# Performance work log

Measured on AMD Instinct MI355X. Metric: run time of the kernel, lower is better.

The kernel has to match this reference:

```python
"""Hybrid bidirectional encoder trunk: DEPTH layers of parallel head groups.

Each layer: x -> RMSNorm -> ONE combined input projection whose columns are
partitioned into two head groups that read the same normalised input:
  group A (1024 wide, 8 heads x 128): 2-D neighbourhood attention over the
    (ROWS x GRID_W) token grid, window min(8, ROWS) x 16 clamped at borders,
    learned per-head relative-position bias over the 2-D offset, QK-norm.
  group B (1024 wide, 8 query heads / 2 kv heads x 128): windowed GQA with
    +-128 token band, rotary (theta 1e4, full head dim), QK-norm and a learned
    per-head sink logit, computed in banded 128-query blocks.
Group outputs are RMS-normalised per group, concatenated, and sent through ONE
output projection into the residual stream. Then RMSNorm -> gated ConvFFN
(up-projection, centred depthwise conv width 3 over positions, SiLU gate,
down-projection) -> residual.

Inputs: x (BATCH, SEQ, D_MODEL) float32, positions (SEQ,) int32, per-layer
weights stacked on a leading DEPTH axis. Output: (BATCH, SEQ, D_MODEL).
"""
import math
import jax, jax.numpy as jnp
from jax import lax
import numpy as np

D_MODEL = 2048
BATCH = 1
SEQ = 8192
DEPTH = 4

HEAD_DIM = 128
GRID_W = 64
NA_HEADS = 8
NA_WIDTH = NA_HEADS * HEAD_DIM
NA_WIN_R = 8
NA_WIN_C = 16
WA_HEADS = 8
WA_KV_HEADS = 2
WA_WIDTH = WA_HEADS * HEAD_DIM
WA_KV_WIDTH = WA_KV_HEADS * HEAD_DIM
WA_WINDOW = 128
WA_BLOCK = 128
MIX_WIDTH = NA_WIDTH + WA_WIDTH
PROJ_SPLITS = (NA_WIDTH, NA_WIDTH, NA_WIDTH, WA_WIDTH, WA_KV_WIDTH, WA_KV_WIDTH)
PROJ_WIDTH = sum(PROJ_SPLITS)
D_FF = 5632
CONV_W = 3
ROPE_THETA = 10000.0
EPS = 1e-6
NEG = -1e30


def rms_norm(x, g):
    xf = x.astype(jnp.float32)
    y = xf * lax.rsqrt(jnp.mean(xf * xf, axis=-1, keepdims=True) + EPS)
    return (y * g.astype(jnp.float32)).astype(x.dtype)


def rope(x, positions):
    d = x.shape[-1]
    inv = ROPE_THETA ** (-jnp.arange(0, d, 2, dtype=jnp.float32) / d)
    ang = positions.astype(jnp.float32)[:, None] * inv[None, :]
    cos = jnp.cos(ang)[None, :, None, :]
    sin = jnp.sin(ang)[None, :, None, :]
    xf = x.astype(jnp.float32)
    x1, x2 = xf[..., : d // 2], xf[..., d // 2:]
    out = jnp.concatenate([x1 * cos - x2 * sin, x2 * cos + x1 * sin], axis=-1)
    return out.astype(x.dtype)


def neighborhood_attention(q, k, v, rpb):
    """q,k,v: (B, S, H, D); rpb: (H, 2*NA_WIN_R-1, 2*NA_WIN_C-1)."""
    b, s, h, d = q.shape
    rows = s // GRID_W
    wr = min(NA_WIN_R, rows)
    wc = NA_WIN_C
    qg = q.reshape(b, rows, GRID_W, h, d)
    kg = k.reshape(b, rows, GRID_W, h, d)
    vg = v.reshape(b, rows, GRID_W, h, d)
    r = jnp.arange(rows)
    row_start = jnp.clip(r - wr // 2, 0, rows - wr)
    row_idx = row_start[:, None] + jnp.arange(wr)[None, :]
    k_rows = kg[:, row_idx]
    v_rows = vg[:, row_idx]
    c = jnp.arange(GRID_W)
    col_start = jnp.clip(c - wc // 2, 0, GRID_W - wc)
    col_mask = (c[None, :] >= col_start[:, None]) & (c[None, :] < col_start[:, None] + wc)
    dr = row_idx - r[:, None] + (NA_WIN_R - 1)
    dc = jnp.clip(c[None, :] - c[:, None], -(wc - 1), wc - 1) + (NA_WIN_C - 1)
    bias = rpb[:, dr]
    bias = bias[:, :, :, dc]
    bias = jnp.transpose(bias, (0, 1, 3, 2, 4)).astype(jnp.float32)
    scale = 1.0 / math.sqrt(d)
    sc = jnp.einsum('brqhd,brwkhd->bhrqwk', qg, k_rows).astype(jnp.float32) * scale
    sc = sc + bias[None]
    sc = jnp.where(col_mask[:, None, :], sc, NEG)
    shp = sc.shape
    p = jax.nn.softmax(sc.reshape(shp[:-2] + (wr * GRID_W,)), axis=-1).reshape(shp)
    out = jnp.einsum('bhrqwk,brwkhd->brqhd', p.astype(v.dtype), v_rows)
    return out.reshape(b, s, h * d)


def windowed_gqa_sink(q, k, v, sink):
    """q: (B, S, HQ, D); k,v: (B, S, HKV, D); sink: (HQ,)."""
    b, s, hq, d = q.shape
    hkv = k.shape[2]
    g = hq // hkv
    nb = s // WA_BLOCK
    qb = q.reshape(b, nb, WA_BLOCK, hkv, g, d)
    pad = ((0, 0), (WA_BLOCK, WA_BLOCK), (0, 0), (0, 0))
    kp = jnp.pad(k, pad).reshape(b, nb + 2, WA_BLOCK, hkv, d)
    vp = jnp.pad(v, pad).reshape(b, nb + 2, WA_BLOCK, hkv, d)
    kw = jnp.concatenate([kp[:, :-2], kp[:, 1:-1], kp[:, 2:]], axis=2)
    vw = jnp.concatenate([vp[:, :-2], vp[:, 1:-1], vp[:, 2:]], axis=2)
    blk = jnp.arange(nb)[:, None]
    qpos = blk * WA_BLOCK + jnp.arange(WA_BLOCK)[None, :]
    kpos = (blk - 1) * WA_BLOCK + jnp.arange(3 * WA_BLOCK)[None, :]
    diff = kpos[:, None, :] - qpos[:, :, None]
    valid = (jnp.abs(diff) <= WA_WINDOW) & (kpos[:, None, :] >= 0) & (kpos[:, None, :] < s)
    scale = 1.0 / math.sqrt(d)
    sc = jnp.einsum('bnqhgd,bnkhd->bhgnqk', qb, kw).astype(jnp.float32) * scale
    sc = jnp.where(valid, sc, NEG)
    sink_l = sink.astype(jnp.float32).reshape(hkv, g)[None, :, :, None, None, None]
    m = jnp.maximum(jnp.max(sc, axis=-1, keepdims=True), sink_l)
    e = jnp.exp(sc - m)
    p = e / (jnp.sum(e, axis=-1, keepdims=True) + jnp.exp(sink_l - m))
    out = jnp.einsum('bhgnqk,bnkhd->bnqhgd', p.astype(v.dtype), vw)
    return out.reshape(b, s, hq * d)


def depthwise_conv(u, w, bias):
    up = jnp.pad(u, ((0, 0), (1, 1), (0, 0)))
    return up[:, :-2] * w[0] + up[:, 1:-1] * w[1] + up[:, 2:] * w[2] + bias


def setup_inputs(seed: int = 0) -> dict:
    key = jax.random.key(seed)
    ks = jax.random.split(key, 20)
    f32 = jnp.float32
    nrm = lambda k, shp, sc: jax.random.normal(k, shp, f32) * sc
    centre = jnp.zeros((CONV_W, 1), f32).at[CONV_W // 2].set(1.0)
    return {
        "x": nrm(ks[0], (BATCH, SEQ, D_MODEL), 1.0),
        "positions": jnp.arange(SEQ, dtype=jnp.int32),
        "ln1_g": 1.0 + nrm(ks[1], (DEPTH, D_MODEL), 0.02),
        "w_in": nrm(ks[2], (DEPTH, D_MODEL, PROJ_WIDTH), D_MODEL ** -0.5),
        "qn_a": 1.0 + nrm(ks[3], (DEPTH, HEAD_DIM), 0.02),
        "kn_a": 1.0 + nrm(ks[4], (DEPTH, HEAD_DIM), 0.02),
        "rpb": nrm(ks[5], (DEPTH, NA_HEADS, 2 * NA_WIN_R - 1, 2 * NA_WIN_C - 1), 0.1),
        "qn_b": 1.0 + nrm(ks[6], (DEPTH, HEAD_DIM), 0.02),
        "kn_b": 1.0 + nrm(ks[7], (DEPTH, HEAD_DIM), 0.02),
        "sink": nrm(ks[8], (DEPTH, WA_HEADS), 0.5),
        "on_a": 1.0 + nrm(ks[9], (DEPTH, NA_WIDTH), 0.02),
        "on_b": 1.0 + nrm(ks[10], (DEPTH, WA_WIDTH), 0.02),
        "w_out": nrm(ks[11], (DEPTH, MIX_WIDTH, D_MODEL), 0.5 * MIX_WIDTH ** -0.5),
        "ln2_g": 1.0 + nrm(ks[12], (DEPTH, D_MODEL), 0.02),
        "w_up": nrm(ks[13], (DEPTH, D_MODEL, 2 * D_FF), D_MODEL ** -0.5),
        "conv_w": centre[None] + nrm(ks[14], (DEPTH, CONV_W, 2 * D_FF), 0.3),
        "conv_b": nrm(ks[15], (DEPTH, 2 * D_FF), 0.01),
        "w_down": nrm(ks[16], (DEPTH, D_FF, D_MODEL), 0.5 * D_FF ** -0.5),
    }


def reference(x, positions, ln1_g, w_in, qn_a, kn_a, rpb, qn_b, kn_b, sink,
              on_a, on_b, w_out, ln2_g, w_up, conv_w, conv_b, w_down):
    b, s, _ = x.shape
    cuts = list(np.cumsum(PROJ_SPLITS)[:-1])
    for l in range(DEPTH):
        h = rms_norm(x, ln1_g[l])
        proj = h @ w_in[l]
        qa, ka, va, qb, kb, vb = jnp.split(proj, cuts, axis=-1)
        qa = rms_norm(qa.reshape(b, s, NA_HEADS, HEAD_DIM), qn_a[l])
        ka = rms_norm(ka.reshape(b, s, NA_HEADS, HEAD_DIM), kn_a[l])
        va = va.reshape(b, s, NA_HEADS, HEAD_DIM)
        oa = neighborhood_attention(qa, ka, va, rpb[l])
        qb = rope(rms_norm(qb.reshape(b, s, WA_HEADS, HEAD_DIM), qn_b[l]), positions)
        kb = rope(rms_norm(kb.reshape(b, s, WA_KV_HEADS, HEAD_DIM), kn_b[l]), positions)
        vb = vb.reshape(b, s, WA_KV_HEADS, HEAD_DIM)
        ob = windowed_gqa_sink(qb, kb, vb, sink[l])
        o = jnp.concatenate([rms_norm(oa, on_a[l]), rms_norm(ob, on_b[l])], axis=-1)
        x = x + o @ w_out[l]
        h2 = rms_norm(x, ln2_g[l])
        u = depthwise_conv(h2 @ w_up[l], conv_w[l], conv_b[l])
        gate, up = u[..., :D_FF], u[..., D_FF:]
        x = x + (jax.nn.silu(gate) * up) @ w_down[l]
    return x
```

## Files before the change

kernel.hip:

```cpp
#include <hip/hip_runtime.h>
#include <hip/hip_cooperative_groups.h>
#include <cstdio>
#include <cstdint>
namespace cg = cooperative_groups;

#define LAS __attribute__((address_space(3)))
typedef unsigned short bf16_t;
typedef short bf16x8 __attribute__((ext_vector_type(8)));
typedef float f32x4 __attribute__((ext_vector_type(4)));
typedef float f32x16 __attribute__((ext_vector_type(16)));
typedef unsigned u32x4 __attribute__((ext_vector_type(4)));
typedef unsigned u32x2 __attribute__((ext_vector_type(2)));

constexpr int S = 8192, D = 2048, DEPTH = 4, PW = 4608, DFF = 5632, UW = 2 * DFF;
constexpr float EPS = 1e-6f;
constexpr float LOG2E = 1.4426950408889634f;
constexpr float QSCALE = 0.08838834764831845f * LOG2E;
constexpr int NWAVES = 8, NTHREADS = 512;
#ifndef PG8_SP2
#define PG8_SP2 1
#endif
constexpr int LDS_BYTES = 149504 + 256;
constexpr int LDS_CTL = 149504;

// ... 66 lines not shown
    asm volatile("s_waitcnt lgkmcnt(0)" ::: "memory"); __builtin_amdgcn_s_barrier(); asm volatile("" ::: "memory");
    const int blk = 4 * wc + fq, p0 = 8 * blk;
    f32x4 wv[2]; float invf[4];
#pragma unroll
    for (int n = 0; n < 2; ++n) wv[n] = ROPE ? *(const f32x4*)(nw + 64 * n + 4 * blk) : *(const f32x4*)(nw + p0 + 4 * n);
#pragma unroll
    for (int j = 0; j < 4; ++j) invf[j] = __builtin_amdgcn_exp2f(-(float)(4 * blk + j) * (2.0f / 128.0f) * 13.287712379549449f);
    const float qs = isq ? QSCALE : 1.0f;
#pragma unroll
    for (int ai = 0; ai < 2; ++ai)
#pragma unroll
        for (int m = 0; m < 4; ++m) {
            asm volatile("" ::: "memory");
            const int rl = ai * HALF + wr * 64 + m * 16 + fr, row = pm * BM + rl;
            const float rs = rstab[rl] * qs;
            f32x4 cs, sn;
            if (ROPE) {
                const float pos = (float)positions[row];
#pragma unroll
                for (int j = 0; j < 4; ++j) { const float ang = pos * invf[j]; double rev = (double)ang * 0.15915494309189535; rev -= __builtin_rint(rev); const float rf = (float)rev;
                    cs[j] = __builtin_amdgcn_cosf(rf); sn[j] = __builtin_amdgcn_sinf(rf); }
            }
            const int kblk = 8 * pm + 4 * ai + 2 * wr + (m >> 1), tl = 16 * (m & 1) + fr;
#pragma unroll
            for (int bj = 0; bj < 2; ++bj) {
                const f32x4 part = *(const LAS f32x4*)(P + (rl * 2 + bj) * 4);
                const float hr = __builtin_amdgcn_rsqf(((part[0] + part[1]) + (part[2] + part[3])) * (1.0f / 128.0f) + EPS) * rs;
                f32x4 y0 = acc[ai][bj][m][0] * hr * wv[0], y1 = acc[ai][bj][m][1] * hr * wv[1];
                if (ROPE) { const f32x4 o0 = y0 * cs - y1 * sn, o1 = y1 * cs + y0 * sn; y0 = o0; y1 = o1; }
                u32x4 w; w.x = cvt_pk_bf16(y0[0], y0[1]); w.y = cvt_pk_bf16(y0[2], y0[3]); w.z = cvt_pk_bf16(y1[0], y1[1]); w.w = cvt_pk_bf16(y1[2], y1[3]);
                bf16_t* qa_ = proj + (size_t)row * PW + pn * BM + bj * HALF + p0;
                bf16_t* ka_ = K2 + ((size_t)(((kh0 + bj) * 256 + kblk) * 8 + (blk >> 1)) * 64 + (blk & 1) * 32 + tl) * 8;
                *(u32x4*)(isk ? ka_ : qa_) = w;
            }
        }
}
__device__ __forceinline__ void v_epi(const f32x4 (&acc)[2][2][4][2], int pm, int wr, int wc, int fr, int fq, const LAS float* rstab, int vh0, bf16_t* V2, LAS bf16_t* T) {
    const int ln = (fq << 4) | fr, dl = ln & 31, hi2 = ln >> 5;
    LAS bf16_t* wp = T + fr * 40 + 8 * fq;
    const LAS bf16_t* rp = T + (4 * hi2) * 40 + dl;
#pragma unroll
    for (int ai = 0; ai < 2; ++ai)
#pragma unroll
        for (int m = 0; m < 4; ++m) {
            const int rl = ai * HALF + wr * 64 + m * 16 + fr;
            const float rs = rstab[rl];
            const int kblk = 8 * pm + 4 * ai + 2 * wr + (m >> 1);
#pragma unroll
            for (int bj = 0; bj < 2; ++bj) {
                const f32x4 v0 = acc[ai][bj][m][0] * rs, v1 = acc[ai][bj][m][1] * rs;
                u32x4 w; w.x = cvt_pk_bf16(v0[0], v0[1]); w.y = cvt_pk_bf16(v0[2], v0[3]); w.z = cvt_pk_bf16(v1[0], v1[1]); w.w = cvt_pk_bf16(v1[2], v1[3]);
                *(LAS u32x4*)wp = w;
                asm volatile("s_waitcnt lgkmcnt(0)" ::: "memory");
                u32x4 o;
                o.x = (unsigned)rp[0 * 40] | ((unsigned)rp[1 * 40] << 16); o.y = (unsigned)rp[2 * 40] | ((unsigned)rp[3 * 40] << 16);
                o.z = (unsigned)rp[8 * 40] | ((unsigned)rp[9 * 40] << 16); o.w = (unsigned)rp[10 * 40] | ((unsigned)rp[11 * 40] << 16);
                asm volatile("s_waitcnt lgkmcnt(0)" ::: "memory");
                *(u32x4*)(V2 + ((size_t)((((vh0 + bj) * 256 + kblk) * 4 + wc) * 2 + (m & 1)) * 64 + ln) * 8) = o;
            }
        }
}

template <bool F32OUT>
__device__ __forceinline__ void res_epi(const f32x4 (&acc)[2][2][4][2], int pm, int pn, int wr, int wc, int fr, int fq, bf16_t* xb, float* xout, float* ssq_next) {
    const int row0 = pm * BM + wr * 64 + fr, col0 = pn * BM + wc * 32 + 8 * fq, ln = (fq << 4) | fr;
#pragma unroll
    for (int ai = 0; ai < 2; ++ai) {
#pragma unroll
        for (int m = 0; m < 4; ++m) {
            const int row = row0 + ai * HALF + m * 16;
            const size_t off = (size_t)row * D + col0;
            u32x4 r[2];
#pragma unroll
            for (int bj = 0; bj < 2; ++bj) r[bj] = *(const u32x4*)(xb + off + bj * HALF);
            float s = 0.f;
#pragma unroll
            for (int bj = 0; bj < 2; ++bj) {
                f32x4 v0 = acc[ai][bj][m][0], v1 = acc[ai][bj][m][1];
                v0[0] += bflo(r[bj].x); v0[1] += bfhi(r[bj].x); v0[2] += bflo(r[bj].y); v0[3] += bfhi(r[bj].y);
                v1[0] += bflo(r[bj].z); v1[1] += bfhi(r[bj].z); v1[2] += bflo(r[bj].w); v1[3] += bfhi(r[bj].w);
                if (F32OUT) { *(f32x4*)(xout + off + bj * HALF) = v0; *(f32x4*)(xout + off + bj * HALF + 4) = v1; }
                s += ((v0[0] * v0[0] + v0[1] * v0[1]) + (v0[2] * v0[2] + v0[3] * v0[3])) + ((v1[0] * v1[0] + v1[1] * v1[1]) + (v1[2] * v1[2] + v1[3] * v1[3]));
                u32x4 w; w.x = cvt_pk_bf16(v0[0], v0[1]); w.y = cvt_pk_bf16(v0[2], v0[3]); w.z = cvt_pk_bf16(v1[0], v1[1]); w.w = cvt_pk_bf16(v1[2], v1[3]);
                *(u32x4*)(xb + off + bj * HALF) = w;
            }
            s += shfl_xor_l(s, 16, ln); s += shfl_xor_l(s, 32, ln);
            ssq_next[(size_t)row * 32 + pn * 4 + wc] = s;
            if (m & 1) asm volatile("" ::: "memory");
        }
    }
}

struct Epi {
    int mode;
    bf16_t* O; int ldc; const float* ssq;
    const float* xin; float* xout; bf16_t* xb; float* ssq_next;
    bf16_t* K2; bf16_t* V2; const int* positions; const float* nqa; const float* nka; const float* nqb; const float* nkb;
    const float* cw; const float* cbv; float* Ub;
    __device__ __forceinline__ void operator()(const f32x4 (&acc)[2][2][4][2], const Unit& u, int wr, int wc, int fr, int fq, const LAS float* rstab, LAS float* X, const LAS float* wtab) const {
        const int row0 = u.pm * BM + wr * 64 + fr;
        if (mode == 2) {
            const int cl0 = wc * 32 + 8 * fq;
#pragma unroll
            for (int ai = 0; ai < 2; ++ai) {
                const int q = 2 * ai + wr;
                float rs0 = rstab[wr * 64 + fr + ai * HALF], rs3 = rstab[wr * 64 + fr + ai * HALF + 48];
                asm volatile("" : "+v"(rs0), "+v"(rs3));
                if (fr == 0) {
#pragma unroll
                    for (int bj = 0; bj < 2; ++bj)
#pragma unroll
                        for (int n = 0; n < 2; ++n) *(LAS f32x4*)(X + ((q * 2 + 0) * 2 + bj) * 128 + cl0 + 4 * n) = acc[ai][bj][0][n] * rs0;
                }
                if (fr == 15) {
#pragma unroll
                    for (int bj = 0; bj < 2; ++bj)
#pragma unroll
                        for (int n = 0; n < 2; ++n) *(LAS f32x4*)(X + ((q * 2 + 1) * 2 + bj) * 128 + cl0 + 4 * n) = acc[ai][bj][3][n] * rs3;
                }
            }
            asm volatile("s_waitcnt lgkmcnt(0)" ::: "memory"); __builtin_amdgcn_s_barrier(); asm volatile("" ::: "memory");
            const int chg = u.pn * HALF + cl0;
#pragma unroll
            for (int ai = 0; ai < 2; ++ai) {
                asm volatile("" ::: "memory");
                const int q = 2 * ai + wr;
                float rs[4];
#pragma unroll
                for (int m = 0; m < 4; ++m) rs[m] = rstab[wr * 64 + fr + ai * HALF + m * 16];
                u32x2 lo[4];
#pragma unroll
                for (int n = 0; n < 2; ++n) {
                    float G[4][4];
#pragma unroll
                    for (int bj = 0; bj < 2; ++bj) {
                        asm volatile("" ::: "memory");
                        f32x4 wt[4];
                        { const LAS float* wp_ = wtab + bj * HALF + cl0 + 4 * n; wt[0] = *(const LAS f32x4*)wp_; wt[1] = *(const LAS f32x4*)(wp_ + 256); wt[2] = *(const LAS f32x4*)(wp_ + 512); wt[3] = *(const LAS f32x4*)(wp_ + 768); }
                        const f32x4 Bp = *(const LAS f32x4*)(X + (((q > 0 ? q - 1 : 0) * 2 + 1) * 2 + bj) * 128 + cl0 + 4 * n);
                        const f32x4 Bn = *(const LAS f32x4*)(X + (((q < 3 ? q + 1 : 3) * 2 + 0) * 2 + bj) * 128 + cl0 + 4 * n);
#pragma unroll
                        for (int j = 0; j < 4; ++j) {
                            __builtin_amdgcn_sched_barrier(0);
                            float V[4], P[4], N[4];
#pragma unroll
                            for (int m = 0; m < 4; ++m) { V[m] = acc[ai][bj][m][n][j] * rs[m];
                                P[m] = __builtin_bit_cast(float, __builtin_amdgcn_mov_dpp(__builtin_bit_cast(int, V[m]), 0x121, 0xf, 0xf, true));
                                N[m] = __builtin_bit_cast(float, __builtin_amdgcn_mov_dpp(__builtin_bit_cast(int, V[m]), 0x12F, 0xf, 0xf, true)); }
#pragma unroll
                            for (int m = 0; m < 4; ++m) {
                                const float pv = (fr > 0) ? P[m] : ((m > 0) ? P[m > 0 ? m - 1 : 0] : Bp[j]);
                                const float nv = (fr < 15) ? N[m] : ((m < 3) ? N[m < 3 ? m + 1 : 3] : Bn[j]);
                                const float cvv = wt[0][j] * pv + wt[1][j] * V[m] + wt[2][j] * nv + wt[3][j];
                                if (bj == 0) G[m][j] = cvv;
                                else { const float g = G[m][j]; G[m][j] = g * __builtin_amdgcn_rcpf(1.0f + __builtin_amdgcn_exp2f(-g * LOG2E)) * cvv; }
                            }
                        }
                    }
#pragma unroll
                    for (int m = 0; m < 4; ++m) {
                        const int rl = ai * HALF + wr * 64 + m * 16 + fr;
                        u32x2 ov; ov.x = cvt_pk_bf16(G[m][0], G[m][1]); ov.y = cvt_pk_bf16(G[m][2], G[m][3]);
                        if (n == 0) lo[m] = ov;
                        else { u32x4 o4; o4.x = lo[m].x; o4.y = lo[m].y; o4.z = ov.x; o4.w = ov.y;
                            const int grow = u.pm * 254 - 1 + rl; const int rsel = ((rl >= 1) && (rl <= 254) && (grow < S)) ? grow : S;
                            bf16_t* dst = O + (size_t)rsel * ldc + chg;
                            *(u32x4*)dst = o4; }
                    }
                }
            }
        } else if (mode == 0) {
            const int pn = u.pn;
            if ((pn >= 8 && pn < 12) || pn == 17) v_epi(acc, u.pm, wr, wc, fr, fq, rstab, (pn == 17) ? 8 : 2 * (pn - 8), V2, (LAS bf16_t*)X + (wr * 4 + wc) * 640);
            else if (pn >= 12) qk_epi<true>(acc, u.pm, pn, wr, wc, fr, fq, rstab, X, (pn == 16) ? nkb : nqb, pn != 16, pn == 16, 8, O, K2, positions);
            else qk_epi<false>(acc, u.pm, pn, wr, wc, fr, fq, rstab, X, (pn < 4) ? nqa : nka, pn < 4, pn >= 4, 2 * (pn - 4), O, K2, positions);
        } else if (mode == 3) {
            res_epi<true>(acc, u.pm, u.pn, wr, wc, fr, fq, xb, xout, ssq_next);
        } else {
            res_epi<false>(acc, u.pm, u.pn, wr, wc, fr, fq, xb, xout, ssq_next);
        }
    }
};

__device__ __forceinline__ void gemm_phase(LAS unsigned char* lds, const Gemm g, const StaticOrder& S_, const Epi& E, const int tid) {
    const int wid = __builtin_amdgcn_readfirstlane(tid >> 6), lane = tid & 63, wr = wid >> 2, wc = wid & 3, fr = lane & 15, fq = lane >> 4;
    const int K = g.K, nt = K / BK;
    unsigned voffA[2], voffB[2];
#pragma unroll
    for (int i = 0; i < 2; ++i) { int R, C; stage_rc(tid * 16 + i * 8192, R, C); const int Rb = (R & ~31) + perm32(R & 31);
        voffA[i] = (unsigned)(R * K + C) * 2u; voffB[i] = (unsigned)(Rb * K + C) * 2u; }
    const size_t kstep = (size_t)(BK * 2);
    const size_t hstep = (size_t)HALF * K * 2;
    const size_t tstep = 2 * hstep;
    const unsigned ldsw = (unsigned)wid * 1024u;
    const int aoff = lds_byte(wr * 64 + fr, fq * 8), boff = lds_byte(wc * 32 + fr, fq * 8);
#define PG8_SA(b, h) (((b) * 2 + (h)) * HTB)
#define PG8_SB(b, h) ((4 + (b) * 2 + (h)) * HTB)
#define PG8_STAGE(bufoff, gbase, voff) do { _Pragma("unroll") for (int _i = 0; _i < 2; ++_i) \
        __builtin_amdgcn_global_load_lds((const unsigned*)((const char*)(gbase) + (voff)[_i]), (LAS unsigned*)(lds + (bufoff) + ldsw + _i * 8192), 16, 0, 0); } while (0)
#define PG8_LDA(dst, b, h) do { _Pragma("unroll") for (int m = 0; m < 4; ++m) _Pragma("unroll") for (int k = 0; k < 2; ++k) dst[m][k] = *(const LAS bf16x8*)(lds + PG8_SA(b, h) + aoff + m * 2048 + k * 1024); } while (0)
#define PG8_LDB(dst, b, h) do { _Pragma("unroll") for (int n = 0; n < 2; ++n) _Pragma("unroll") for (int k = 0; k < 2; ++k) dst[n][k] = *(const LAS bf16x8*)(lds + PG8_SB(b, h) + boff + n * 2048 + k * 1024); } while (0)
#define PG8_MMA(ai, bj, At, Bt) do { __builtin_amdgcn_s_setprio(1); _Pragma("unroll") for (int m = 0; m < 4; ++m) _Pragma("unroll") for (int n = 0; n < 2; ++n) _Pragma("unroll") for (int k = 0; k < 2; ++k) \
        acc[ai][bj][m][n] = __builtin_amdgcn_mfma_f32_16x16x32_bf16(Bt[n][k], At[m][k], acc[ai][bj][m][n], 0, 0, 0); __builtin_amdgcn_s_setprio(0); } while (0)
#define PG8_WAIT_V(n) asm volatile("s_waitcnt vmcnt(" #n ")" ::: "memory")
#define PG8_WAIT_L(n) asm volatile("s_waitcnt lgkmcnt(" #n ")" ::: "memory")
#define PG8_BAR __builtin_amdgcn_s_barrier()
#define PG8_SCHED __builtin_amdgcn_sched_barrier(0)
    Unit cur, nxt; int ui = 0;
    if (!S_.next(0, cur)) return;
    f32x4 acc[2][2][4][2];
#pragma unroll
    for (int a = 0; a < 2; ++a)
#pragma unroll
        for (int b = 0; b < 2; ++b)
#pragma unroll
            for (int m = 0; m < 4; ++m)
#pragma unroll
                for (int n = 0; n < 2; ++n) acc[a][b][m][n] = (f32x4){0.f, 0.f, 0.f, 0.f};
    bf16x8 At[4][2], B0[2][2], B1[2][2];
    const long astep = (long)g.arow_step * K * 2, aoff0 = (long)g.arow_off * K * 2;
    const char* cA = (const char*)g.A + (long)cur.pm * astep + aoff0; const char* cB = (const char*)g.Bt + (size_t)cur.pn * tstep;
    LAS float* rstab = (LAS float*)(lds + 8 * HTB);
#define PG8_RSTAB(unit, par) do { int tr_ = tid; asm volatile("" : "+v"(tr_)); if ((E.mode == 0 || E.mode == 2) && tr_ < 256) { const int gr_ = (unit).pm * g.arow_step + g.arow_off + tr_; const bool ok_ = gr_ >= 0 && gr_ < g.M; const f32x4* sp_ = (const f32x4*)(E.ssq + (size_t)(ok_ ? gr_ : 0) * 32); f32x4 t4_ = sp_[0]; \
        _Pragma("unroll") for (int q_ = 1; q_ < 8; ++q_) t4_ = t4_ + sp_[q_]; \
        rstab[(par) * 256 + tr_] = ok_ ? __builtin_amdgcn_rsqf(((t4_[0] + t4_[1]) + (t4_[2] + t4_[3])) * (1.0f / D) + EPS) : 0.f;     \
        if (E.mode == 2) { const int c_ = (unit).pn * HALF + (tr_ & 127) + (tr_ >> 7) * DFF; LAS float* wt_ = rstab + 2560 + (par) * 1024 + tr_;     \
            wt_[0] = E.cw[c_]; wt_[256] = E.cw[UW + c_]; wt_[512] = E.cw[2 * UW + c_]; wt_[768] = E.cbv[c_]; } } } while (0)
#if PG8_SP2
    PG8_STAGE(PG8_SB(0, 0), cB, voffB); PG8_STAGE(PG8_SB(0, 1), cB + hstep, voffB); PG8_STAGE(PG8_SA(0, 0), cA, voffA); PG8_STAGE(PG8_SA(0, 1), cA + hstep, voffA);
    PG8_RSTAB(cur, 0);
    if (wr == 1) PG8_BAR;
    PG8_WAIT_V(2); PG8_BAR;
    PG8_STAGE(PG8_SB(1, 0), cB + kstep, voffB); PG8_STAGE(PG8_SA(1, 0), cA + kstep, voffA); PG8_STAGE(PG8_SB(1, 1), cB + hstep + kstep, voffB);
    PG8_WAIT_V(6); PG8_BAR;
#else
    PG8_STAGE(PG8_SB(0, 0), cB, voffB); PG8_STAGE(PG8_SA(0, 0), cA, voffA); PG8_STAGE(PG8_SB(0, 1), cB + hstep, voffB); PG8_STAGE(PG8_SA(0, 1), cA + hstep, voffA);
    if (wr == 1) PG8_BAR;
    PG8_WAIT_V(4); PG8_BAR;
    PG8_STAGE(PG8_SB(1, 0), cB + kstep, voffB); PG8_STAGE(PG8_SA(1, 0), cA + kstep, voffA); PG8_STAGE(PG8_SB(1, 1), cB + hstep + kstep, voffB);
    PG8_WAIT_V(6); PG8_BAR;
#endif
    for (;;) {
        const bool has_next = S_.next(ui + 1, nxt);
        const char* nA = has_next ? (const char*)g.A + (long)nxt.pm * astep + aoff0 : cA; const char* nB = has_next ? (const char*)g.Bt + (size_t)nxt.pn * tstep : cB;
        for (int t = 0; t < nt; t += 2) {
            const bool last = (t == nt - 2);
            const char* a1 = cA + (size_t)(t + 1) * kstep;
            const char* a2 = last ? nA : cA + (size_t)(t + 2) * kstep; const char* b2 = last ? nB : cB + (size_t)(t + 2) * kstep;
            const char* a3 = a2 + kstep; const char* b3 = b2 + kstep;
#if PG8_SP2
            PG8_LDB(B0, 0, 0); PG8_LDB(B1, 0, 1); PG8_SCHED; PG8_LDA(At, 0, 0); PG8_STAGE(PG8_SA(1, 1), a1 + hstep, voffA);
            PG8_WAIT_V(8); PG8_WAIT_L(0); PG8_BAR; PG8_MMA(0, 0, At, B0); PG8_MMA(0, 1, At, B1); PG8_BAR; PG8_SCHED;
            PG8_LDA(At, 0, 1); PG8_STAGE(PG8_SB(0, 0), b2, voffB); PG8_STAGE(PG8_SB(0, 1), b2 + hstep, voffB); PG8_STAGE(PG8_SA(0, 0), a2, voffA);
            PG8_WAIT_V(8); PG8_WAIT_L(0); PG8_BAR; PG8_MMA(1, 0, At, B0); PG8_MMA(1, 1, At, B1); PG8_BAR; PG8_SCHED;
            PG8_LDB(B0, 1, 0); PG8_LDB(B1, 1, 1); PG8_SCHED; PG8_LDA(At, 1, 0); PG8_STAGE(PG8_SA(0, 1), a2 + hstep, voffA);
            PG8_WAIT_V(8); PG8_WAIT_L(0); PG8_BAR; PG8_MMA(0, 0, At, B0); PG8_MMA(0, 1, At, B1); PG8_BAR; PG8_SCHED;
            PG8_LDA(At, 1, 1); PG8_STAGE(PG8_SB(1, 0), b3, voffB); PG8_STAGE(PG8_SB(1, 1), b3 + hstep, voffB); PG8_STAGE(PG8_SA(1, 0), a3, voffA);
            PG8_WAIT_V(8); PG8_WAIT_L(0); PG8_BAR; PG8_MMA(1, 0, At, B0); PG8_MMA(1, 1, At, B1); PG8_BAR; PG8_SCHED;
        #else
            PG8_LDB(B0, 0, 0); PG8_SCHED; PG8_LDA(At, 0, 0); PG8_STAGE(PG8_SA(1, 1), a1 + hstep, voffA);
            PG8_WAIT_L(8); PG8_BAR; PG8_WAIT_L(0); PG8_MMA(0, 0, At, B0); PG8_BAR; PG8_SCHED;
            PG8_LDB(B1, 0, 1); PG8_STAGE(PG8_SB(0, 0), b2, voffB);
            PG8_BAR; PG8_WAIT_L(0); PG8_MMA(0, 1, At, B1); PG8_BAR;
            PG8_LDA(At, 0, 1); PG8_STAGE(PG8_SA(0, 0), a2, voffA);
            PG8_BAR; PG8_WAIT_L(0); PG8_MMA(1, 0, At, B0); PG8_BAR; PG8_SCHED;
            PG8_STAGE(PG8_SB(0, 1), b2 + hstep, voffB);
            PG8_WAIT_V(6); PG8_BAR; PG8_MMA(1, 1, At, B1); PG8_BAR;
            PG8_LDB(B0, 1, 0); PG8_SCHED; PG8_LDA(At, 1, 0); PG8_STAGE(PG8_SA(0, 1), a2 + hstep, voffA);
            PG8_WAIT_L(8); PG8_BAR; PG8_WAIT_L(0); PG8_MMA(0, 0, At, B0); PG8_BAR; PG8_SCHED;
            PG8_LDB(B1, 1, 1); PG8_STAGE(PG8_SB(1, 0), b3, voffB);
            PG8_BAR; PG8_WAIT_L(0); PG8_MMA(0, 1, At, B1); PG8_BAR;
            PG8_LDA(At, 1, 1); PG8_STAGE(PG8_SA(1, 0), a3, voffA);
            PG8_BAR; PG8_WAIT_L(0); PG8_MMA(1, 0, At, B0); PG8_BAR; PG8_SCHED;
            PG8_STAGE(PG8_SB(1, 1), b3 + hstep, voffB);
            PG8_WAIT_V(6); PG8_BAR; PG8_MMA(1, 1, At, B1); PG8_BAR;
#endif
}
        if (wr == 0) PG8_BAR;
        { int t_e = tid; asm volatile("" : "+v"(t_e)); const int fr_e = t_e & 15, fq_e = (t_e >> 4) & 3;
          E(acc, cur, wr, wc, fr_e, fq_e, rstab + (ui & 1) * 256, rstab + 512, rstab + 2560 + (ui & 1) * 1024); }
        if (!has_next) break;
#pragma unroll
        for (int a = 0; a < 2; ++a)
#pragma unroll
            for (int b = 0; b < 2; ++b)
#pragma unroll
                for (int m = 0; m < 4; ++m)
#pragma unroll
                    for (int n = 0; n < 2; ++n) acc[a][b][m][n] = (f32x4){0.f, 0.f, 0.f, 0.f};
        cur = nxt; cA = nA; cB = nB; ++ui;
        PG8_RSTAB(cur, ui & 1);
        if (wr == 1) PG8_BAR;
    }
    PG8_WAIT_V(0);
    PG8_BAR;
#undef PG8_SA
#undef PG8_SB
#undef PG8_STAGE
#undef PG8_LDA
#undef PG8_LDB
#undef PG8_MMA
#undef PG8_WAIT_V
#undef PG8_WAIT_L
#undef PG8_BAR
#undef PG8_SCHED
#undef PG8_RSTAB
}
}

__device__ __forceinline__ void transpose_item(const float* W, int K, int N, const float* g0, const float* g1, bf16_t* WT, LAS unsigned* T, int item, int lane, bool gate_up_interleave = false, bool rope_heads = false) {
    constexpr int PD = 36;
    const int nblk = N / 128, kb = item / nblk, nb = item % nblk, k0 = 64 * kb, n0 = 128 * nb;
    const float* gp = g0 ? (k0 < 1024 ? g0 + k0 : g1 + (k0 - 1024)) : nullptr;
    const int dn0 = gate_up_interleave ? ((nb < DFF / 128) ? 256 * nb : 256 * (nb - DFF / 128) + 128) : n0;
    const int l31 = lane & 31, kh = (lane >> 5) * 2;
    const float* wp = W + (size_t)(k0 + kh) * N + n0 + 4 * l31;
#pragma unroll 4
    for (int i = 0; i < 16; ++i) {
        const int kk = 4 * i + kh;
        f32x4 va = __builtin_nontemporal_load((const f32x4*)(wp + (size_t)(4 * i) * N)), vb = __builtin_nontemporal_load((const f32x4*)(wp + (size_t)(4 * i + 1) * N));
        if (gp) { va = va * gp[kk]; vb = vb * gp[kk + 1]; }
#pragma unroll
        for (int e = 0; e < 4; ++e) T[(4 * l31 + e) * PD + (kk >> 1)] = cvt_pk_bf16(va[e], vb[e]);
    }
    asm volatile("s_waitcnt lgkmcnt(0)" ::: "memory");
    const int c = lane & 7;
#pragma unroll 4
    for (int it = 0; it < 16; ++it) {
        const int n = 8 * it + (lane >> 3);
        const u32x4 o = *(const LAS u32x4*)(T + n * PD + 4 * c);
        const int nd = (rope_heads && nb >= 24 && nb < 34) ? ((n < 64) ? (8 * (n >> 2) + (n & 3)) : (8 * ((n - 64) >> 2) + 4 + (n & 3))) : n;
        *(u32x4*)(WT + (size_t)(dn0 + nd) * K + k0 + 8 * c) = o;
    }
    asm volatile("s_waitcnt lgkmcnt(0)" ::: "memory");
}

__device__ __forceinline__ void attn_finish(f32x16 (&o)[4], float l, LAS float* red, int w, int lane, bf16_t* outp  ) {
    const int ql = lane & 31, hi = lane >> 5;
    const float lt = l + shfl_xor_l(l, 32, lane);
    const float inv = 1.0f / lt;
    float ss = 0.f;
#pragma unroll
    for (int db = 0; db < 4; ++db)
#pragma unroll
        for (int i = 0; i < 16; ++i) { o[db][i] *= inv; ss += o[db][i] * o[db][i]; }
    ss += shfl_xor_l(ss, 32, lane);
    if (hi == 0) red[w * 32 + ql] = ss;
    __syncthreads();
    float tot = 0.f;
#pragma unroll
    for (int w2 = 0; w2 < 8; ++w2) tot += red[w2 * 32 + ql];
    const float rstd = __builtin_amdgcn_rsqf(tot * (1.0f / 1024.0f) + EPS);
#pragma unroll
    for (int db = 0; db < 4; ++db)
#pragma unroll
        for (int gp = 0; gp < 2; ++gp) {
            u32x2 a, b;
            a.x = cvt_pk_bf16(o[db][8 * gp + 0] * rstd, o[db][8 * gp + 1] * rstd); a.y = cvt_pk_bf16(o[db][8 * gp + 2] * rstd, o[db][8 * gp + 3] * rstd);
            b.x = cvt_pk_bf16(o[db][8 * gp + 4] * rstd, o[db][8 * gp + 5] * rstd); b.y = cvt_pk_bf16(o[db][8 * gp + 6] * rstd, o[db][8 * gp + 7] * rstd);
            const unsigned sx = hi ? a.x : b.x, sy = hi ? a.y : b.y;
            const unsigned rx = __builtin_amdgcn_ds_bpermute((lane ^ 32) << 2, (int)sx), ry = __builtin_amdgcn_ds_bpermute((lane ^ 32) << 2, (int)sy);
            u32x4 w4;
            if (hi == 0) { w4.x = a.x; w4.y = a.y; w4.z = rx; w4.w = ry; } else { w4.x = rx; w4.y = ry; w4.z = b.x; w4.w = b.y; }
            *(u32x4*)(outp + 32 * db + 16 * gp + 8 * hi) = w4;
        }
}

template <bool NA>
__device__ __forceinline__ void attn_unit(const bf16_t* qp, const bf16_t* kp, const bf16_t* vp, int lo, int nblk, int tq, int r, int qc, const LAS float* rpl, float m, float l,
                                          LAS float* red, int w, int lane, bf16_t* outp) {
    const int hi = lane >> 5;
    bf16x8 qf[8], kf[8], vf[8];
#pragma unroll
    for (int c = 0; c < 8; ++c) qf[c] = *(const bf16x8*)(qp + 16 * c);
#pragma unroll
    for (int c = 0; c < 8; ++c) kf[c] = *(const bf16x8*)(kp + 512 * c);
#pragma unroll
    for (int c = 0; c < 8; ++c) vf[c] = *(const bf16x8*)(vp + 512 * c);
    f32x16 o[4];
#pragma unroll
    for (int db = 0; db < 4; ++db)
#pragma unroll
        for (int i = 0; i < 16; ++i) o[db][i] = 0.f;
    const int cs = min(max(qc - 8, 0), 48);
#pragma unroll 1
    for (int n = 0; n < nblk; ++n) {
        const int adv = (n + 1 < nblk) ? 4096 : 0;
        f32x16 s;
#pragma unroll
        for (int i = 0; i < 16; ++i) s[i] = 0.f;
#pragma unroll
        for (int c = 0; c < 8; ++c) s = __builtin_amdgcn_mfma_f32_32x32x16_bf16(kf[c], qf[c], s, 0, 0, 0);
        __builtin_amdgcn_sched_barrier(0);
        kp += adv;
#pragma unroll
        for (int c = 0; c < 8; ++c) kf[c] = *(const bf16x8*)(kp + 512 * c);
        __builtin_amdgcn_sched_barrier(0);
        const int kblk = lo + n;
        if (NA) {
            const int krow = kblk >> 1, kc0 = 32 * (kblk & 1) + 4 * hi;
            const LAS float* rpr = rpl + (krow - r + 7) * 31 + (kc0 - qc + 15);
            const int vb = kc0 - cs;
            float bias[16];
#pragma unroll
            for (int i = 0; i < 16; ++i) bias[i] = rpr[8 * (i >> 2) + (i & 3)];
#pragma unroll
            for (int i = 0; i < 16; ++i) asm volatile("" : "+v"(bias[i]));
#pragma unroll
            for (int i = 0; i < 16; ++i) {
                const int off = 8 * (i >> 2) + (i & 3);
                s[i] = ((unsigned)(vb + off) < 16u) ? (s[i] + bias[i]) : -INFINITY;
            }
        } else if (kblk - (tq >> 5) == -4 || kblk - (tq >> 5) == 4) {
            const int k0 = kblk * 32 + 4 * hi - tq;
#pragma unroll
            for (int i = 0; i < 16; ++i) { const int dlt = k0 + 8 * (i >> 2) + (i & 3); s[i] = (dlt >= -128 && dlt <= 128) ? s[i] : -INFINITY; }
        }
        float mx = fmaxf(fmaxf(fmaxf(s[0], s[1]), fmaxf(s[2], s[3])), fmaxf(fmaxf(s[4], s[5]), fmaxf(s[6], s[7])));
        mx = fmaxf(mx, fmaxf(fmaxf(fmaxf(s[8], s[9]), fmaxf(s[10], s[11])), fmaxf(fmaxf(s[12], s[13]), fmaxf(s[14], s[15]))));
        mx = fmaxf(mx, shfl_xor_l(mx, 32, lane));
        const float mn = fmaxf(m, mx);
        if (__builtin_amdgcn_ballot_w64(mn > m) != 0ull) {
            const float alpha = __builtin_amdgcn_exp2f(m - mn);
            l *= alpha;
#pragma unroll
            for (int db = 0; db < 4; ++db) o[db] = o[db] * alpha;
            m = mn;
        }
        float sum = 0.f;
#pragma unroll
        for (int i = 0; i < 16; ++i) { s[i] = __builtin_amdgcn_exp2f(s[i] - m); sum += s[i]; }
        l += sum;
        bf16x8 pf[2];
#pragma unroll
        for (int j = 0; j < 2; ++j) {
            u32x4 wv; wv.x = cvt_pk_bf16(s[8 * j + 0], s[8 * j + 1]); wv.y = cvt_pk_bf16(s[8 * j + 2], s[8 * j + 3]); wv.z = cvt_pk_bf16(s[8 * j + 4], s[8 * j + 5]); wv.w = cvt_pk_bf16(s[8 * j + 6], s[8 * j + 7]);
            pf[j] = __builtin_bit_cast(bf16x8, wv);
        }
#pragma unroll
        for (int db = 0; db < 4; ++db)
#pragma unroll
            for (int j = 0; j < 2; ++j) o[db] = __builtin_amdgcn_mfma_f32_32x32x16_bf16(vf[db * 2 + j], pf[j], o[db], 0, 0, 0);
        __builtin_amdgcn_sched_barrier(0);
        vp += adv;
#pragma unroll
        for (int c = 0; c < 8; ++c) vf[c] = *(const bf16x8*)(vp + 512 * c);
        __builtin_amdgcn_sched_barrier(0);
    }
    attn_finish(o, l, red, w, lane, outp);
}

#define XB_TMO      128
#define XB_XCNT(j)  (256  + 64 * (j))
#define XB_XSUB(j)  (1280 + 64 * (j))
#define XB_XGEN(j)  (2304 + 64 * (j))
#define XB_TOP      3328
#define XB_TOPGEN   3392
#define XCD_BAR_WORDS 3456
#define XB_SPIN_CAP (1u << 18)

__device__ __forceinline__ unsigned xb_ld(unsigned* p)              { return __hip_atomic_load(p, __ATOMIC_RELAXED, __HIP_MEMORY_SCOPE_AGENT); }
__device__ __forceinline__ unsigned xb_add(unsigned* p, unsigned v) { return __hip_atomic_fetch_add(p, v, __ATOMIC_RELAXED, __HIP_MEMORY_SCOPE_AGENT); }
__device__ __forceinline__ unsigned xb_xcc_id() { return (unsigned)__builtin_amdgcn_s_getreg((3 << 11) | 20) & 0xFu; }
#define XB_SPIN(cond, bar) do { unsigned _sp = 0; while (cond) { __builtin_amdgcn_s_sleep(1); \
    if ((++_sp & 255u) == 0u) { if (xb_ld(&(bar)[XB_TMO])) break; if (_sp > XB_SPIN_CAP) { atomicAdd(&(bar)[XB_TMO], 1u); break; } } } } while (0)

struct XcdBarrier {
    unsigned* bar; unsigned x;
    volatile LAS unsigned* st;
};

__device__ __forceinline__ XcdBarrier xcd_barrier_post(unsigned* bar, volatile LAS unsigned* st) {
    XcdBarrier b; b.bar = bar; b.x = xb_xcc_id(); b.st = st;
    if (threadIdx.x == 0) (void)xb_add(&bar[XB_XCNT(b.x)], 1u);
    return b;
}
__device__ __forceinline__ void xcd_barrier_complete(unsigned* bar, unsigned x, unsigned& nloc, unsigned& nx) {
    const unsigned G = gridDim.x * gridDim.y * gridDim.z;
    unsigned sum, cnt, mine, sp = 0u;
    for (;;) {
        sum = 0u; cnt = 0u; mine = 0u;
#pragma unroll
        for (unsigned j = 0; j < 16; ++j) { const unsigned c = xb_ld(&bar[XB_XCNT(j)]); sum += c; cnt += (c > 0u) ? 1u : 0u; mine = (j == x) ? c : mine; }
        if (sum == G) break;
        __builtin_amdgcn_s_sleep(1);
        if ((++sp & 255u) == 0u) { if (xb_ld(&bar[XB_TMO])) break; if (sp > XB_SPIN_CAP) { atomicAdd(&bar[XB_TMO], 1u); break; } }
    }
    nloc = mine > 0u ? mine : 1u; nx = cnt > 0u ? cnt : 1u;
}

__device__ __forceinline__ void xcd_barrier(const XcdBarrier& b) {
    asm volatile("s_waitcnt vmcnt(0)" ::: "memory");
    __syncthreads();
    if (threadIdx.x == 0) {
        unsigned* bar = b.bar;
        __builtin_amdgcn_s_waitcnt(0);
        unsigned nloc = b.st[0], nx = b.st[1];
        if (nloc == 0u) { xcd_barrier_complete(bar, b.x, nloc, nx); b.st[0] = nloc; b.st[1] = nx; }
        const unsigned old = xb_add(&bar[XB_XSUB(b.x)], 1u);
        const unsigned gen = old / nloc;
        if (old + 1u == (gen + 1u) * nloc) {
            __builtin_amdgcn_fence(__ATOMIC_RELEASE, "agent");
            asm volatile("s_waitcnt vmcnt(0)" ::: "memory");
            const unsigned og = xb_add(&bar[XB_TOP], 1u);
            const unsigned tg = og / nx;
            if (og + 1u == (tg + 1u) * nx) xb_add(&bar[XB_TOPGEN], 1u);
            else XB_SPIN(xb_ld(&bar[XB_TOPGEN]) == tg, bar);
            __builtin_amdgcn_fence(__ATOMIC_ACQUIRE, "agent");
            xb_add(&bar[XB_XGEN(b.x)], 1u);
            asm volatile("s_waitcnt vmcnt(0)" ::: "memory");
        } else {
            XB_SPIN(xb_ld(&bar[XB_XGEN(b.x)]) == gen, bar);
            __builtin_amdgcn_fence(__ATOMIC_ACQUIRE, "agent");
            asm volatile("s_waitcnt vmcnt(0)" ::: "memory");
        }
    }
    __syncthreads();
}


__device__ __forceinline__ void grid_barrier(cg::grid_group& grid, int wave) {
    asm volatile("s_waitcnt vmcnt(0) lgkmcnt(0)" ::: "memory");
    grid.sync();
    if (wave == 0) { __builtin_amdgcn_fence(__ATOMIC_ACQUIRE, "agent"); asm volatile("s_waitcnt vmcnt(0)" ::: "memory"); }
    __syncthreads();
}

// ... 140 lines not shown
```

Baseline: 3.265 ms.

## Pre-tile weights into LDS layout, reorder NA key blocks, skip redundant bf16 writeback

Weight transposition now stores B in a pre-swizzled, tile-contiguous layout matching the LDS stage format, so GEMM B staging uses contiguous 32KB k-steps with linear per-thread offsets instead of strided row gathers. Neighbourhood attention visits key blocks in a rotated order modulo 8 rows, changing the memory access pattern across waves. The final F32 residual epilogue skips the bf16 copy and sum-of-squares store. These aim to improve load coalescing and cut unneeded writes. The risks are a mismatch between the new layout and any other readers of the weights, and different online-softmax accumulation order.

```diff
diff --git a/kernel.hip b/kernel.hip
--- a/kernel.hip
+++ b/kernel.hip
@@ -172,10 +172,10 @@
                 if (F32OUT) { *(f32x4*)(xout + off + bj * HALF) = v0; *(f32x4*)(xout + off + bj * HALF + 4) = v1; }
                 s += ((v0[0] * v0[0] + v0[1] * v0[1]) + (v0[2] * v0[2] + v0[3] * v0[3])) + ((v1[0] * v1[0] + v1[1] * v1[1]) + (v1[2] * v1[2] + v1[3] * v1[3]));
                 u32x4 w; w.x = cvt_pk_bf16(v0[0], v0[1]); w.y = cvt_pk_bf16(v0[2], v0[3]); w.z = cvt_pk_bf16(v1[0], v1[1]); w.w = cvt_pk_bf16(v1[2], v1[3]);
-                *(u32x4*)(xb + off + bj * HALF) = w;
-            }
-            s += shfl_xor_l(s, 16, ln); s += shfl_xor_l(s, 32, ln);
-            ssq_next[(size_t)row * 32 + pn * 4 + wc] = s;
+                if (!F32OUT) *(u32x4*)(xb + off + bj * HALF) = w;
+            }
+            if (!F32OUT) { s += shfl_xor_l(s, 16, ln); s += shfl_xor_l(s, 32, ln);
+                ssq_next[(size_t)row * 32 + pn * 4 + wc] = s; }
             if (m & 1) asm volatile("" ::: "memory");
         }
     }
@@ -278,7 +278,7 @@
     unsigned voffA[2], voffB[2];
 #pragma unroll
     for (int i = 0; i < 2; ++i) { int R, C; stage_rc(tid * 16 + i * 8192, R, C); const int Rb = (R & ~31) + perm32(R & 31);
-        voffA[i] = (unsigned)(R * K + C) * 2u; voffB[i] = (unsigned)(Rb * K + C) * 2u; }
+        voffA[i] = (unsigned)(R * K + C) * 2u; voffB[i] = (unsigned)(tid * 16 + i * 8192); (void)Rb; }
     const size_t kstep = (size_t)(BK * 2);
     const size_t hstep = (size_t)HALF * K * 2;
     const size_t tstep = 2 * hstep;
@@ -309,7 +309,8 @@
                 for (int n = 0; n < 2; ++n) acc[a][b][m][n] = (f32x4){0.f, 0.f, 0.f, 0.f};
     bf16x8 At[4][2], B0[2][2], B1[2][2];
     const long astep = (long)g.arow_step * K * 2, aoff0 = (long)g.arow_off * K * 2;
-    const char* cA = (const char*)g.A + (long)cur.pm * astep + aoff0; const char* cB = (const char*)g.Bt + (size_t)cur.pn * tstep;
+    const char* cA = (const char*)g.A + (long)cur.pm * astep + aoff0; const size_t kstepB = 32768, hstepB = 16384, tstepB = (size_t)nt * 32768;
+    const char* cB = (const char*)g.Bt + (size_t)cur.pn * tstepB;
     LAS float* rstab = (LAS float*)(lds + 8 * HTB);
 #define PG8_RSTAB(unit, par) do { int tr_ = tid; asm volatile("" : "+v"(tr_)); if ((E.mode == 0 || E.mode == 2) && tr_ < 256) { const int gr_ = (unit).pm * g.arow_step + g.arow_off + tr_; const bool ok_ = gr_ >= 0 && gr_ < g.M; const f32x4* sp_ = (const f32x4*)(E.ssq + (size_t)(ok_ ? gr_ : 0) * 32); f32x4 t4_ = sp_[0]; \
         _Pragma("unroll") for (int q_ = 1; q_ < 8; ++q_) t4_ = t4_ + sp_[q_]; \
@@ -317,35 +318,35 @@
         if (E.mode == 2) { const int c_ = (unit).pn * HALF + (tr_ & 127) + (tr_ >> 7) * DFF; LAS float* wt_ = rstab + 2560 + (par) * 1024 + tr_;     \
             wt_[0] = E.cw[c_]; wt_[256] = E.cw[UW + c_]; wt_[512] = E.cw[2 * UW + c_]; wt_[768] = E.cbv[c_]; } } } while (0)
 #if PG8_SP2
-    PG8_STAGE(PG8_SB(0, 0), cB, voffB); PG8_STAGE(PG8_SB(0, 1), cB + hstep, voffB); PG8_STAGE(PG8_SA(0, 0), cA, voffA); PG8_STAGE(PG8_SA(0, 1), cA + hstep, voffA);
+    PG8_STAGE(PG8_SB(0, 0), cB, voffB); PG8_STAGE(PG8_SB(0, 1), cB + hstepB, voffB); PG8_STAGE(PG8_SA(0, 0), cA, voffA); PG8_STAGE(PG8_SA(0, 1), cA + hstep, voffA);
     PG8_RSTAB(cur, 0);
     if (wr == 1) PG8_BAR;
     PG8_WAIT_V(2); PG8_BAR;
-    PG8_STAGE(PG8_SB(1, 0), cB + kstep, voffB); PG8_STAGE(PG8_SA(1, 0), cA + kstep, voffA); PG8_STAGE(PG8_SB(1, 1), cB + hstep + kstep, voffB);
+    PG8_STAGE(PG8_SB(1, 0), cB + kstepB, voffB); PG8_STAGE(PG8_SA(1, 0), cA + kstep, voffA); PG8_STAGE(PG8_SB(1, 1), cB + hstepB + kstepB, voffB);
     PG8_WAIT_V(6); PG8_BAR;
 #else
-    PG8_STAGE(PG8_SB(0, 0), cB, voffB); PG8_STAGE(PG8_SA(0, 0), cA, voffA); PG8_STAGE(PG8_SB(0, 1), cB + hstep, voffB); PG8_STAGE(PG8_SA(0, 1), cA + hstep, voffA);
+    PG8_STAGE(PG8_SB(0, 0), cB, voffB); PG8_STAGE(PG8_SA(0, 0), cA, voffA); PG8_STAGE(PG8_SB(0, 1), cB + hstepB, voffB); PG8_STAGE(PG8_SA(0, 1), cA + hstep, voffA);
     if (wr == 1) PG8_BAR;
     PG8_WAIT_V(4); PG8_BAR;
-    PG8_STAGE(PG8_SB(1, 0), cB + kstep, voffB); PG8_STAGE(PG8_SA(1, 0), cA + kstep, voffA); PG8_STAGE(PG8_SB(1, 1), cB + hstep + kstep, voffB);
+    PG8_STAGE(PG8_SB(1, 0), cB + kstepB, voffB); PG8_STAGE(PG8_SA(1, 0), cA + kstep, voffA); PG8_STAGE(PG8_SB(1, 1), cB + hstepB + kstepB, voffB);
     PG8_WAIT_V(6); PG8_BAR;
 #endif
     for (;;) {
         const bool has_next = S_.next(ui + 1, nxt);
-        const char* nA = has_next ? (const char*)g.A + (long)nxt.pm * astep + aoff0 : cA; const char* nB = has_next ? (const char*)g.Bt + (size_t)nxt.pn * tstep : cB;
+        const char* nA = has_next ? (const char*)g.A + (long)nxt.pm * astep + aoff0 : cA; const char* nB = has_next ? (const char*)g.Bt + (size_t)nxt.pn * tstepB : cB;
         for (int t = 0; t < nt; t += 2) {
             const bool last = (t == nt - 2);
             const char* a1 = cA + (size_t)(t + 1) * kstep;
-            const char* a2 = last ? nA : cA + (size_t)(t + 2) * kstep; const char* b2 = last ? nB : cB + (size_t)(t + 2) * kstep;
-            const char* a3 = a2 + kstep; const char* b3 = b2 + kstep;
+            const char* a2 = last ? nA : cA + (size_t)(t + 2) * kstep; const char* b2 = last ? nB : cB + (size_t)(t + 2) * kstepB;
+            const char* a3 = a2 + kstep; const char* b3 = b2 + kstepB;
 #if PG8_SP2
             PG8_LDB(B0, 0, 0); PG8_LDB(B1, 0, 1); PG8_SCHED; PG8_LDA(At, 0, 0); PG8_STAGE(PG8_SA(1, 1), a1 + hstep, voffA);
             PG8_WAIT_V(8); PG8_WAIT_L(0); PG8_BAR; PG8_MMA(0, 0, At, B0); PG8_MMA(0, 1, At, B1); PG8_BAR; PG8_SCHED;
-            PG8_LDA(At, 0, 1); PG8_STAGE(PG8_SB(0, 0), b2, voffB); PG8_STAGE(PG8_SB(0, 1), b2 + hstep, voffB); PG8_STAGE(PG8_SA(0, 0), a2, voffA);
+            PG8_LDA(At, 0, 1); PG8_STAGE(PG8_SB(0, 0), b2, voffB); PG8_STAGE(PG8_SB(0, 1), b2 + hstepB, voffB); PG8_STAGE(PG8_SA(0, 0), a2, voffA);
             PG8_WAIT_V(8); PG8_WAIT_L(0); PG8_BAR; PG8_MMA(1, 0, At, B0); PG8_MMA(1, 1, At, B1); PG8_BAR; PG8_SCHED;
             PG8_LDB(B0, 1, 0); PG8_LDB(B1, 1, 1); PG8_SCHED; PG8_LDA(At, 1, 0); PG8_STAGE(PG8_SA(0, 1), a2 + hstep, voffA);
             PG8_WAIT_V(8); PG8_WAIT_L(0); PG8_BAR; PG8_MMA(0, 0, At, B0); PG8_MMA(0, 1, At, B1); PG8_BAR; PG8_SCHED;
-            PG8_LDA(At, 1, 1); PG8_STAGE(PG8_SB(1, 0), b3, voffB); PG8_STAGE(PG8_SB(1, 1), b3 + hstep, voffB); PG8_STAGE(PG8_SA(1, 0), a3, voffA);
+            PG8_LDA(At, 1, 1); PG8_STAGE(PG8_SB(1, 0), b3, voffB); PG8_STAGE(PG8_SB(1, 1), b3 + hstepB, voffB); PG8_STAGE(PG8_SA(1, 0), a3, voffA);
             PG8_WAIT_V(8); PG8_WAIT_L(0); PG8_BAR; PG8_MMA(1, 0, At, B0); PG8_MMA(1, 1, At, B1); PG8_BAR; PG8_SCHED;
         #else
             PG8_LDB(B0, 0, 0); PG8_SCHED; PG8_LDA(At, 0, 0); PG8_STAGE(PG8_SA(1, 1), a1 + hstep, voffA);
@@ -354,7 +355,7 @@
             PG8_BAR; PG8_WAIT_L(0); PG8_MMA(0, 1, At, B1); PG8_BAR;
             PG8_LDA(At, 0, 1); PG8_STAGE(PG8_SA(0, 0), a2, voffA);
             PG8_BAR; PG8_WAIT_L(0); PG8_MMA(1, 0, At, B0); PG8_BAR; PG8_SCHED;
-            PG8_STAGE(PG8_SB(0, 1), b2 + hstep, voffB);
+            PG8_STAGE(PG8_SB(0, 1), b2 + hstepB, voffB);
             PG8_WAIT_V(6); PG8_BAR; PG8_MMA(1, 1, At, B1); PG8_BAR;
             PG8_LDB(B0, 1, 0); PG8_SCHED; PG8_LDA(At, 1, 0); PG8_STAGE(PG8_SA(0, 1), a2 + hstep, voffA);
             PG8_WAIT_L(8); PG8_BAR; PG8_WAIT_L(0); PG8_MMA(0, 0, At, B0); PG8_BAR; PG8_SCHED;
@@ -362,7 +363,7 @@
             PG8_BAR; PG8_WAIT_L(0); PG8_MMA(0, 1, At, B1); PG8_BAR;
             PG8_LDA(At, 1, 1); PG8_STAGE(PG8_SA(1, 0), a3, voffA);
             PG8_BAR; PG8_WAIT_L(0); PG8_MMA(1, 0, At, B0); PG8_BAR; PG8_SCHED;
-            PG8_STAGE(PG8_SB(1, 1), b3 + hstep, voffB);
+            PG8_STAGE(PG8_SB(1, 1), b3 + hstepB, voffB);
             PG8_WAIT_V(6); PG8_BAR; PG8_MMA(1, 1, At, B1); PG8_BAR;
 #endif
 }
@@ -420,7 +421,8 @@
         const int n = 8 * it + (lane >> 3);
         const u32x4 o = *(const LAS u32x4*)(T + n * PD + 4 * c);
         const int nd = (rope_heads && nb >= 24 && nb < 34) ? ((n < 64) ? (8 * (n >> 2) + (n & 3)) : (8 * ((n - 64) >> 2) + 4 + (n & 3))) : n;
-        *(u32x4*)(WT + (size_t)(dn0 + nd) * K + k0 + 8 * c) = o;
+        const int nf = dn0 + nd, rw = nf & 127, x5 = rw & 31, slot = (rw & ~31) + 16 * ((x5 >> 2) & 1) + 4 * (x5 >> 3) + (x5 & 3);
+        *(u32x4*)((char*)WT + ((size_t)((nf >> 8) * (K / 64) + (k0 >> 6)) * 2 + ((nf >> 7) & 1)) * 16384 + pg8::lds_byte(slot, 8 * c)) = o;
     }
     asm volatile("s_waitcnt lgkmcnt(0)" ::: "memory");
 }
@@ -461,6 +463,9 @@
                                           LAS float* red, int w, int lane, bf16_t* outp) {
     const int hi = lane >> 5;
     bf16x8 qf[8], kf[8], vf[8];
+#define ATT_BLK(n_) (NA ? (2 * ((((n_) >> 1) - (lo >> 1)) & 7) + ((n_) & 1)) : (n_))
+    const bf16_t* const kp0 = kp; const bf16_t* const vp0 = vp;
+    { const int b0 = ATT_BLK(0); kp = kp0 + b0 * 4096; vp = vp0 + b0 * 4096; }
 #pragma unroll
     for (int c = 0; c < 8; ++c) qf[c] = *(const bf16x8*)(qp + 16 * c);
 #pragma unroll
@@ -475,18 +480,18 @@
     const int cs = min(max(qc - 8, 0), 48);
 #pragma unroll 1
     for (int n = 0; n < nblk; ++n) {
-        const int adv = (n + 1 < nblk) ? 4096 : 0;
+        const int bcur = ATT_BLK(n), bnxt = (n + 1 < nblk) ? ATT_BLK(n + 1) : bcur;
         f32x16 s;
 #pragma unroll
         for (int i = 0; i < 16; ++i) s[i] = 0.f;
 #pragma unroll
         for (int c = 0; c < 8; ++c) s = __builtin_amdgcn_mfma_f32_32x32x16_bf16(kf[c], qf[c], s, 0, 0, 0);
         __builtin_amdgcn_sched_barrier(0);
-        kp += adv;
+        kp = kp0 + bnxt * 4096;
 #pragma unroll
         for (int c = 0; c < 8; ++c) kf[c] = *(const bf16x8*)(kp + 512 * c);
         __builtin_amdgcn_sched_barrier(0);
-        const int kblk = lo + n;
+        const int kblk = lo + bcur;
         if (NA) {
             const int krow = kblk >> 1, kc0 = 32 * (kblk & 1) + 4 * hi;
             const LAS float* rpr = rpl + (krow - r + 7) * 31 + (kc0 - qc + 15);
@@ -532,7 +537,7 @@
 #pragma unroll
             for (int j = 0; j < 2; ++j) o[db] = __builtin_amdgcn_mfma_f32_32x32x16_bf16(vf[db * 2 + j], pf[j], o[db], 0, 0, 0);
         __builtin_amdgcn_sched_barrier(0);
-        vp += adv;
+        vp = vp0 + bnxt * 4096;
 #pragma unroll
         for (int c = 0; c < 8; ++c) vf[c] = *(const bf16x8*)(vp + 512 * c);
         __builtin_amdgcn_sched_barrier(0);
```

Result: no change. 3.212 ms (-1.6%).
